# Performance work log

Measured on AMD Instinct MI355X. Metric: run time of the kernel, lower is better.

The kernel has to match this reference:

```python
import jax, jax.numpy as jnp
from jax import lax
import numpy as np

D_MODEL = 1024
BATCH = 32
SEQ = 2048
DEPTH = 1
DEC_BATCH = 16
DEC_SEQ = 16
PAST_LEN = 4096

CHUNK = 64
HEAD_DIM = 64
H_A = 8
H_B = 8
W_A = H_A * HEAD_DIM
W_B = H_B * HEAD_DIM
BAND_CHUNKS = 8
BAND_PAST = BAND_CHUNKS * CHUNK
BAND_LEN = BAND_PAST + CHUNK
MAX_REL = 128
Q_BLOCK = 128
PLE_DIM = 256
PEER_HEADS = 8
PEER_DK = 128
N_KEYS = 128
N_EXPERTS = N_KEYS * N_KEYS
PEER_TOPK = 16
PEER_TOKEN_BLOCK = 256
RMS_EPS = 1e-6
FORGET_BIAS_INIT = 3.0
IN_W = 3 * W_A + H_A + 3 * W_B + 2 * D_MODEL
IN_SPLITS = [int(s) for s in np.cumsum([W_A, W_A, W_A, H_A, W_B, W_B, W_B, D_MODEL])]


def rms_norm(x, g):
    xf = x.astype(jnp.float32)
    y = xf * lax.rsqrt(jnp.mean(xf * xf, axis=-1, keepdims=True) + RMS_EPS)
    return (y * g.astype(jnp.float32)).astype(x.dtype)


def mixer_projections(h, g_mix, w_in, b_f, qn_a, kn_a, qn_b, kn_b):
    B, T, _ = h.shape
    n1 = rms_norm(h, g_mix)
    z = n1 @ w_in
    qa, ka, va, fl, qb, kb, vb, ga, gb = jnp.split(z, IN_SPLITS, axis=-1)
    qa = rms_norm(qa.reshape(B, T, H_A, HEAD_DIM), qn_a)
    ka = rms_norm(ka.reshape(B, T, H_A, HEAD_DIM), kn_a)
    va = va.reshape(B, T, H_A, HEAD_DIM)
    qb = rms_norm(qb.reshape(B, T, H_B, HEAD_DIM), qn_b)
    kb = rms_norm(kb.reshape(B, T, H_B, HEAD_DIM), kn_b)
    vb = vb.reshape(B, T, H_B, HEAD_DIM)
    log_f = jax.nn.log_sigmoid(fl.astype(jnp.float32) + b_f.astype(jnp.float32))
    return qa, ka, va, log_f, qb, kb, vb, jax.nn.sigmoid(ga), jax.nn.sigmoid(gb)


def forgetting_attention_prompt(q, k, v, log_f):
    B, T, H, Dh = q.shape
    c = jnp.cumsum(log_f, axis=1)
    cT = c.transpose(0, 2, 1)
    nb = T // Q_BLOCK
    qb = q.reshape(B, nb, Q_BLOCK, H, Dh).transpose(1, 0, 2, 3, 4)
    cb = cT.reshape(B, H, nb, Q_BLOCK).transpose(2, 0, 1, 3)
    kpos = jnp.arange(T)
    scale = HEAD_DIM ** -0.5

    def block(args):
        i, qi, ci = args
        s = jnp.einsum('bqhd,bkhd->bhqk', qi, k).astype(jnp.float32) * scale
        s = s + ci[..., None] - cT[:, :, None, :]
        qpos = i * Q_BLOCK + jnp.arange(Q_BLOCK)
        s = jnp.where(kpos[None, :] <= qpos[:, None], s, -jnp.inf)
        p = jax.nn.softmax(s, axis=-1).astype(v.dtype)
        return jnp.einsum('bhqk,bkhd->bqhd', p, v)

    out = lax.map(block, (jnp.arange(nb), qb, cb))
    return out.transpose(1, 0, 2, 3, 4).reshape(B, T, H * Dh)


def forgetting_attention_sample(q, k_new, v_new, logf_new, k_cache, v_cache, logf_cache):
    B, n, H, Dh = q.shape
    P = k_cache.shape[1]
    k = jnp.concatenate([k_cache.astype(k_new.dtype), k_new], axis=1)
    v = jnp.concatenate([v_cache.astype(v_new.dtype), v_new], axis=1)
    c = jnp.cumsum(jnp.concatenate([logf_cache.astype(jnp.float32), logf_new], axis=1), axis=1)
    cT = c.transpose(0, 2, 1)
    s = jnp.einsum('bqhd,bkhd->bhqk', q, k).astype(jnp.float32) * (HEAD_DIM ** -0.5)
    s = s + cT[:, :, P:, None] - cT[:, :, None, :]
    mask = jnp.arange(P + n)[None, :] <= (P + jnp.arange(n))[:, None]
    s = jnp.where(mask, s, -jnp.inf)
    p = jax.nn.softmax(s, axis=-1).astype(v.dtype)
    return jnp.einsum('bhqk,bkhd->bqhd', p, v).reshape(B, n, H * Dh)


def rel_bias_lookup(rel_bias, rel):
    idx = jnp.clip(rel, -MAX_REL, MAX_REL) + MAX_REL
    return rel_bias[:, idx].astype(jnp.float32)


def chunk_band_prompt(q, k, v, rel_bias):
    B, T, H, Dh = q.shape
    nc = T // CHUNK
    kp = jnp.pad(k, ((0, 0), (BAND_PAST, 0), (0, 0), (0, 0)))
    vp = jnp.pad(v, ((0, 0), (BAND_PAST, 0), (0, 0), (0, 0)))
    qc = q.reshape(B, nc, CHUNK, H, Dh).transpose(1, 0, 2, 3, 4)
    i = jnp.arange(CHUNK)
    j = jnp.arange(BAND_LEN)
    bias = rel_bias_lookup(rel_bias, (j[None, :] - BAND_PAST) - i[:, None])
    scale = HEAD_DIM ** -0.5

    def chunk(args):
        c, qi = args
        kb = lax.dynamic_slice_in_dim(kp, c * CHUNK, BAND_LEN, axis=1)
        vb = lax.dynamic_slice_in_dim(vp, c * CHUNK, BAND_LEN, axis=1)
        s = jnp.einsum('bqhd,bkhd->bhqk', qi, kb).astype(jnp.float32) * scale + bias
        s = jnp.where(j >= BAND_PAST - c * CHUNK, s, -jnp.inf)
        p = jax.nn.softmax(s, axis=-1).astype(vb.dtype)
        return jnp.einsum('bhqk,bkhd->bqhd', p, vb)

    out = lax.map(chunk, (jnp.arange(nc), qc))
    return out.transpose(1, 0, 2, 3, 4).reshape(B, T, H * Dh)


def chunk_band_sample(q, k_new, v_new, k_cache, v_cache, rel_bias):
    B, n, H, Dh = q.shape
    L = k_cache.shape[1]
    k = jnp.concatenate([k_cache.astype(k_new.dtype), k_new], axis=1)
    v = jnp.concatenate([v_cache.astype(v_new.dtype), v_new], axis=1)
    i = jnp.arange(n)
    j = jnp.arange(L + n)
    bias = rel_bias_lookup(rel_bias, (j[None, :] - L) - i[:, None])
    s = jnp.einsum('bqhd,bkhd->bhqk', q, k).astype(jnp.float32) * (HEAD_DIM ** -0.5) + bias
    p = jax.nn.softmax(s, axis=-1).astype(v.dtype)
    return jnp.einsum('bhqk,bkhd->bqhd', p, v).reshape(B, n, H * Dh)


def peer_ffn(x, w_q, sub_keys, u, v):
    T, D = x.shape
    pad = (-T) % PEER_TOKEN_BLOCK
    xb = jnp.pad(x, ((0, pad), (0, 0))).reshape(-1, PEER_TOKEN_BLOCK, D)

    def block(xi):
        t = xi.shape[0]
        q = (xi @ w_q).reshape(t, PEER_HEADS, 2, PEER_DK // 2)
        s = jnp.einsum('thpc,hpnc->thpn', q, sub_keys).astype(jnp.float32)
        top_s, top_i = lax.top_k(s, PEER_TOPK)
        cand_s = (top_s[:, :, 0, :, None] + top_s[:, :, 1, None, :]).reshape(t, PEER_HEADS, PEER_TOPK * PEER_TOPK)
        cand_i = (top_i[:, :, 0, :, None] * N_KEYS + top_i[:, :, 1, None, :]).reshape(t, PEER_HEADS, PEER_TOPK * PEER_TOPK)
        best_s, pos = lax.top_k(cand_s, PEER_TOPK)
        idx = jnp.take_along_axis(cand_i, pos, axis=-1)
        g = jax.nn.softmax(best_s, axis=-1)
        hid = jax.nn.gelu(jnp.einsum('thkd,td->thk', u[idx], xi).astype(jnp.float32))
        wgt = (g * hid).astype(xi.dtype)
        return jnp.einsum('thk,thkd->td', wgt, v[idx])

    return lax.map(block, xb).reshape(-1, D)[:T]


def merge_and_channel(h, ya, yb, ga, gb, p_l, w_up_a, w_up_b, w_out, g_ffn, peer_wq, peer_subkeys,
                      peer_u, peer_v, g_ple, w_ple_gate, w_ple_proj):
    merged = ga * (ya @ w_up_a) + gb * (yb @ w_up_b)
    h = h + merged @ w_out
    B, T, D = h.shape
    n2 = rms_norm(h, g_ffn)
    h = h + peer_ffn(n2.reshape(B * T, D), peer_wq, peer_subkeys, peer_u, peer_v).reshape(B, T, D)
    gate = jax.nn.sigmoid(rms_norm(h, g_ple) @ w_ple_gate)
    return h + gate * (p_l @ w_ple_proj)


def setup_inputs(seed: int = 0) -> dict:
    key = jax.random.key(seed)
    ks = jax.random.split(key, 28)
    nrm = lambda k, shape, s=1.0: jax.random.normal(k, shape, jnp.float32) * s
    lb = min(BAND_PAST, PAST_LEN)
    return {
        "x_prompt": nrm(ks[0], (BATCH, SEQ, D_MODEL)),
        "x_sample": nrm(ks[1], (DEC_BATCH, DEC_SEQ, D_MODEL)),
        "cache_a_k": nrm(ks[2], (DEPTH, DEC_BATCH, PAST_LEN, H_A, HEAD_DIM)),
        "cache_a_v": nrm(ks[3], (DEPTH, DEC_BATCH, PAST_LEN, H_A, HEAD_DIM)),
        "cache_a_logf": jax.nn.log_sigmoid(nrm(ks[4], (DEPTH, DEC_BATCH, PAST_LEN, H_A)) + FORGET_BIAS_INIT),
        "cache_b_k": nrm(ks[5], (DEPTH, DEC_BATCH, lb, H_B, HEAD_DIM)),
        "cache_b_v": nrm(ks[6], (DEPTH, DEC_BATCH, lb, H_B, HEAD_DIM)),
        "p_prompt": nrm(ks[7], (DEPTH, BATCH, SEQ, PLE_DIM)),
        "p_sample": nrm(ks[8], (DEPTH, DEC_BATCH, DEC_SEQ, PLE_DIM)),
        "g_mix": 1.0 + nrm(ks[9], (DEPTH, D_MODEL), 0.02),
        "w_in": nrm(ks[10], (DEPTH, D_MODEL, IN_W), D_MODEL ** -0.5),
        "b_f": FORGET_BIAS_INIT + nrm(ks[11], (DEPTH, H_A), 0.1),
        "qn_a": 1.0 + nrm(ks[12], (DEPTH, HEAD_DIM), 0.02),
        "kn_a": 1.0 + nrm(ks[13], (DEPTH, HEAD_DIM), 0.02),
        "qn_b": 1.0 + nrm(ks[14], (DEPTH, HEAD_DIM), 0.02),
        "kn_b": 1.0 + nrm(ks[15], (DEPTH, HEAD_DIM), 0.02),
        "rel_bias_b": nrm(ks[16], (DEPTH, H_B, 2 * MAX_REL + 1), 0.1),
        "w_up_a": nrm(ks[17], (DEPTH, W_A, D_MODEL), W_A ** -0.5),
        "w_up_b": nrm(ks[18], (DEPTH, W_B, D_MODEL), W_B ** -0.5),
        "w_out": nrm(ks[19], (DEPTH, D_MODEL, D_MODEL), D_MODEL ** -0.5),
        "g_ffn": 1.0 + nrm(ks[20], (DEPTH, D_MODEL), 0.02),
        "peer_wq": nrm(ks[21], (DEPTH, D_MODEL, PEER_HEADS * PEER_DK), D_MODEL ** -0.5),
        "peer_subkeys": nrm(ks[22], (DEPTH, PEER_HEADS, 2, N_KEYS, PEER_DK // 2), (PEER_DK // 2) ** -0.5),
        "peer_u": nrm(ks[23], (DEPTH, N_EXPERTS, D_MODEL), D_MODEL ** -0.5),
        "peer_v": nrm(ks[24], (DEPTH, N_EXPERTS, D_MODEL), 0.25),
        "g_ple": 1.0 + nrm(ks[25], (DEPTH, D_MODEL), 0.02),
        "w_ple_gate": nrm(ks[26], (DEPTH, D_MODEL, D_MODEL), D_MODEL ** -0.5),
        "w_ple_proj": nrm(ks[27], (DEPTH, PLE_DIM, D_MODEL), PLE_DIM ** -0.5),
    }


def reference(x_prompt, x_sample, cache_a_k, cache_a_v, cache_a_logf, cache_b_k, cache_b_v, p_prompt, p_sample,
              g_mix, w_in, b_f, qn_a, kn_a, qn_b, kn_b, rel_bias_b, w_up_a, w_up_b, w_out, g_ffn,
              peer_wq, peer_subkeys, peer_u, peer_v, g_ple, w_ple_gate, w_ple_proj):
    hp, hs = x_prompt, x_sample
    akp, avp, afp, bkp, bvp = [], [], [], [], []
    aks, avs, afs, bks, bvs = [], [], [], [], []
    for l in range(DEPTH):
        proj = (g_mix[l], w_in[l], b_f[l], qn_a[l], kn_a[l], qn_b[l], kn_b[l])
        chan = (w_up_a[l], w_up_b[l], w_out[l], g_ffn[l], peer_wq[l], peer_subkeys[l], peer_u[l], peer_v[l],
                g_ple[l], w_ple_gate[l], w_ple_proj[l])
        qa, ka, va, lf, qb, kb, vb, ga, gb = mixer_projections(hp, *proj)
        ya = forgetting_attention_prompt(qa, ka, va, lf)
        yb = chunk_band_prompt(qb, kb, vb, rel_bias_b[l])
        hp = merge_and_channel(hp, ya, yb, ga, gb, p_prompt[l], *chan)
        akp.append(ka); avp.append(va); afp.append(lf)
        bkp.append(kb[:, -BAND_PAST:]); bvp.append(vb[:, -BAND_PAST:])
        qa, ka, va, lf, qb, kb, vb, ga, gb = mixer_projections(hs, *proj)
        ya = forgetting_attention_sample(qa, ka, va, lf, cache_a_k[l], cache_a_v[l], cache_a_logf[l])
        yb = chunk_band_sample(qb, kb, vb, cache_b_k[l], cache_b_v[l], rel_bias_b[l])
        hs = merge_and_channel(hs, ya, yb, ga, gb, p_sample[l], *chan)
        aks.append(ka); avs.append(va); afs.append(lf); bks.append(kb); bvs.append(vb)
    return (hp, hs,
            jnp.stack(akp), jnp.stack(avp), jnp.stack(afp), jnp.stack(bkp), jnp.stack(bvp),
# ... rest of the reference not shown
```

## Files before the change

### kernel.hip

```cpp
#include <hip/hip_runtime.h>
#include <hip/hip_cooperative_groups.h>
#include <cstdio>
namespace cg = cooperative_groups;

typedef unsigned short u16;
typedef unsigned int u32;
typedef short bf16x8 __attribute__((ext_vector_type(8)));
typedef short s16x4 __attribute__((ext_vector_type(4)));
typedef float f32x4 __attribute__((ext_vector_type(4)));
typedef unsigned int u32x4 __attribute__((ext_vector_type(4)));
typedef unsigned int u32x2 __attribute__((ext_vector_type(2)));
typedef __bf16 bf16x2_t __attribute__((ext_vector_type(2)));

#define DI __device__ __forceinline__
#define LAUNDER(x) asm volatile("" : "+v"(x))

constexpr int TP = 65536, TS = 256, TT = TP + TS;
constexpr float LOG2E = 1.4426950408889634f;
constexpr float EPS = 1e-6f;
constexpr float U_SCALE = 1024.f, V_SCALE = 128.f;

constexpr size_t O_AK_P = 67371008, O_AV_P = 100925440, O_AF_P = 134479872, O_BK_P = 135004160,
                 O_BV_P = 143392768, O_AK_S = 151781376, O_AV_S = 151912448, O_AF_S = 152043520,
                 O_BK_S = 152045568, O_BV_S = 152176640;
// ... 122 lines not shown
        r0a[i] = *(const u32x4*)(ap + (size_t)i * 32 * lda + ko);
        r0b[i] = *(const u32x4*)(bp + (size_t)i * 32 * ldb + ko);
      }
    }
    gemm_compute(As0, Bs0, acc, wm, wn, r, quad);
#pragma unroll
    for (int i = 0; i < 4; i++) {
      *(u32x4*)(As1 + lo + i * 32 * GSTR) = r1a[i];
      *(u32x4*)(Bs1 + lo + i * 32 * GSTR) = r1b[i];
    }
    __syncthreads();
    {
      const int ko = KOFF(kt + 3);
#pragma unroll
      for (int i = 0; i < 4; i++) {
        r1a[i] = *(const u32x4*)(ap + (size_t)i * 32 * lda + ko);
        r1b[i] = *(const u32x4*)(bp + (size_t)i * 32 * ldb + ko);
      }
    }
    gemm_compute(As1, Bs1, acc, wm, wn, r, quad);
  }
#pragma unroll
  for (int i = 0; i < 4; i++) {
    *(u32x4*)(As0 + lo + i * 32 * GSTR) = r0a[i];
    *(u32x4*)(Bs0 + lo + i * 32 * GSTR) = r0b[i];
  }
  __syncthreads();
  gemm_compute(As0, Bs0, acc, wm, wn, r, quad);
#pragma unroll
  for (int i = 0; i < 4; i++) {
    *(u32x4*)(As1 + lo + i * 32 * GSTR) = r1a[i];
    *(u32x4*)(Bs1 + lo + i * 32 * GSTR) = r1b[i];
  }
  __syncthreads();
  gemm_compute(As1, Bs1, acc, wm, wn, r, quad);
#undef KOFF
}

DI void zero_acc(f32x4 (&acc)[4][4]) {
#pragma unroll
  for (int i = 0; i < 4; i++)
#pragma unroll
    for (int j = 0; j < 4; j++) acc[i][j] = (f32x4){0.f, 0.f, 0.f, 0.f};
}

constexpr int CSTR = 132;
DI void stage_acc(const f32x4 (&acc)[4][4], float* Cs) {
  const int tid = threadIdx.x, lane = tid & 63, w = tid >> 6, wm = w >> 1, wn = w & 1, r = lane & 15, quad = lane >> 4;
  __syncthreads();
#pragma unroll
  for (int mi = 0; mi < 4; mi++)
#pragma unroll
    for (int ni = 0; ni < 4; ni++)
#pragma unroll
      for (int j = 0; j < 4; j++) Cs[(wm * 64 + mi * 16 + quad * 4 + j) * CSTR + wn * 64 + ni * 16 + r] = acc[mi][ni][j];
  __syncthreads();
}
DI u32x2 pack4(f32x4 v) { return (u32x2){pack2(v.x, v.y), pack2(v.z, v.w)}; }
DI f32x4 unpack4(u32x2 p) {
  return (f32x4){__uint_as_float(p.x << 16), __uint_as_float(p.x & 0xffff0000u), __uint_as_float(p.y << 16), __uint_as_float(p.y & 0xffff0000u)};
}

DI void transpose_tile(const float* __restrict__ W, int ldw, int K, const float* __restrict__ g, u16* __restrict__ dst,
                       int k0, int n0, int nsrc0, float* tile) {
  const int tid = threadIdx.x;
  __syncthreads();
  {
    const int ty = tid >> 4, tx = tid & 15;
#pragma unroll
    for (int i = 0; i < 4; i++) {
      int k = ty + i * 16;
      f32x4 v = *(const f32x4*)(W + (size_t)(k0 + k) * ldw + nsrc0 + tx * 4);
      float s = g ? g[k0 + k] : 1.f;
      tile[k * 65 + tx * 4 + 0] = v[0] * s;
      tile[k * 65 + tx * 4 + 1] = v[1] * s;
      tile[k * 65 + tx * 4 + 2] = v[2] * s;
      tile[k * 65 + tx * 4 + 3] = v[3] * s;
    }
  }
  __syncthreads();
  {
    const int n = tid >> 2, kc = (tid & 3) * 16;
    u32 pk[8];
#pragma unroll
    for (int i = 0; i < 8; i++) pk[i] = pack2(tile[(kc + 2 * i) * 65 + n], tile[(kc + 2 * i + 1) * 65 + n]);
    u16* d = dst + (size_t)(n0 + n) * K + k0 + kc;
    *(u32x4*)d = (u32x4){pk[0], pk[1], pk[2], pk[3]};
    *(u32x4*)(d + 8) = (u32x4){pk[4], pk[5], pk[6], pk[7]};
  }
}

DI void conv_unit(const float* __restrict__ src, u16* __restrict__ dst, size_t base, const float* __restrict__ colscale) {
  const int tid = threadIdx.x;
#pragma unroll
  for (int i = 0; i < 4; i++) {
    size_t e = base + (size_t)i * 1024 + tid * 4;
    f32x4 v = *(const f32x4*)(src + e);
    if (colscale) {
      f32x4 gg = *(const f32x4*)(colscale + (e & 1023));
      v = v * gg;
    }
    *(u32x2*)(dst + e) = (u32x2){pack2(v[0], v[1]), pack2(v[2], v[3])};
  }
}

DI void conv_unit_fp8(const float* __restrict__ src, unsigned char* __restrict__ dst, size_t base,
                      const float* __restrict__ colscale, float scale) {
  const int tid = threadIdx.x;
#pragma unroll
  for (int i = 0; i < 4; i++) {
    size_t e = base + (size_t)i * 1024 + tid * 4;
    f32x4 v = *(const f32x4*)(src + e);
    if (colscale) {
      f32x4 gg = *(const f32x4*)(colscale + (e & 1023));
      v = v * gg;
    }
    int w = __builtin_amdgcn_cvt_pk_fp8_f32(v[0] * scale, v[1] * scale, 0, false);
    w = __builtin_amdgcn_cvt_pk_fp8_f32(v[2] * scale, v[3] * scale, w, true);
    *(int*)(dst + (((e & 1023) >> 7) << 21) + ((e >> 10) << 7) + (e & 127)) = w;
  }
}

DI void phase0(const Params& P, char* smem) {
  const int tid = threadIdx.x, lane = tid & 63, w = tid >> 6;
  char* ws = P.ws;
  {
    float* tile = (float*)smem;
    constexpr int T_WIN = 16 * 80, T_UP = 8 * 16, T_SQ = 256, T_PP = 4 * 16;
    constexpr int NT = T_WIN + 2 * T_UP + 3 * T_SQ + T_PP;
    for (int t = blockIdx.x; t < NT; t += gridDim.x) {
      int u = t;
      if (u < T_WIN) {
        int kt = u / 80, nt = u % 80;
        int n0 = nt * 64;
        int ns = n0 < 1536 ? n0 : n0 + 8;
        transpose_tile(P.w_in, 5128, 1024, P.g_mix, (u16*)(ws + W_WIN), kt * 64, n0, ns, tile);
        continue;
      }
      u -= T_WIN;
      if (u < T_UP) { transpose_tile(P.w_up_a, 1024, 512, nullptr, (u16*)(ws + W_WUPA), (u / 16) * 64, (u % 16) * 64, (u % 16) * 64, tile); continue; }
      u -= T_UP;
      if (u < T_UP) { transpose_tile(P.w_up_b, 1024, 512, nullptr, (u16*)(ws + W_WUPB), (u / 16) * 64, (u % 16) * 64, (u % 16) * 64, tile); continue; }
      u -= T_UP;
      if (u < T_SQ) { transpose_tile(P.w_out, 1024, 1024, nullptr, (u16*)(ws + W_WOUT), (u / 16) * 64, (u % 16) * 64, (u % 16) * 64, tile); continue; }
      u -= T_SQ;
      if (u < T_SQ) { transpose_tile(P.peer_wq, 1024, 1024, P.g_ffn, (u16*)(ws + W_WQ), (u / 16) * 64, (u % 16) * 64, (u % 16) * 64, tile); continue; }
      u -= T_SQ;
      if (u < T_SQ) { transpose_tile(P.w_gate, 1024, 1024, P.g_ple, (u16*)(ws + W_WG), (u / 16) * 64, (u % 16) * 64, (u % 16) * 64, tile); continue; }
      u -= T_SQ;
      transpose_tile(P.w_proj, 1024, 256, nullptr, (u16*)(ws + W_WPP), (u / 16) * 64, (u % 16) * 64, (u % 16) * 64, tile);
    }
  }
  {
    constexpr int U_UB = 4096, U_VB = 4096, U_SK = 32, U_PP = 4096, U_PS = 16;
    constexpr int NU = U_UB + U_VB + U_SK + U_PP + U_PS;
    for (int t = blockIdx.x; t < NU; t += gridDim.x) {
      int u = t;
      if (u < U_UB) { conv_unit_fp8(P.peer_u, (unsigned char*)(ws + W_UB), (size_t)u * 4096, P.g_ffn, U_SCALE); continue; }
      u -= U_UB;
      if (u < U_VB) { conv_unit_fp8(P.peer_v, (unsigned char*)(ws + W_VB), (size_t)u * 4096, nullptr, V_SCALE); continue; }
      u -= U_VB;
      if (u < U_SK) { conv_unit(P.peer_sk, (u16*)(ws + W_SK), (size_t)u * 4096, nullptr); continue; }
      u -= U_SK;
      if (u < U_PP) { conv_unit(P.p_p, (u16*)(ws + W_PB), (size_t)u * 4096, nullptr); continue; }
      u -= U_PP;
      conv_unit(P.p_s, (u16*)(ws + W_PB) + (size_t)TP * 256, (size_t)u * 4096, nullptr);
    }
  }
  {
    float* wfl = (float*)smem;
    __syncthreads();
    for (int i = tid; i < 8192; i += 256) {
      int k = i >> 3, h = i & 7;
      wfl[h * 1024 + k] = P.g_mix[k] * P.w_in[(size_t)k * 5128 + 1536 + h];
    }
    __syncthreads();
    u16* XB = (u16*)(ws + W_XB);
    float* RS1 = (float*)(ws + W_RS1);
    for (int t = blockIdx.x * 4 + w; t < TT; t += gridDim.x * 4) {
      const float* xr = t < TP ? P.x_p + (size_t)t * 1024 : P.x_s + (size_t)(t - TP) * 1024;
      f32x4 v[4];
#pragma unroll
      for (int i = 0; i < 4; i++) v[i] = *(const f32x4*)(xr + i * 256 + lane * 4);
      float ss = 0.f;
#pragma unroll
      for (int i = 0; i < 4; i++) ss += v[i][0] * v[i][0] + v[i][1] * v[i][1] + v[i][2] * v[i][2] + v[i][3] * v[i][3];
      float dots[8];
#pragma unroll
      for (int h = 0; h < 8; h++) {
        float d = 0.f;
#pragma unroll
        for (int i = 0; i < 4; i++) {
          f32x4 wv = *(const f32x4*)(wfl + h * 1024 + i * 256 + lane * 4);
          d += v[i][0] * wv[0] + v[i][1] * wv[1] + v[i][2] * wv[2] + v[i][3] * wv[3];
        }
        dots[h] = d;
      }
      ss = wave_sum(ss);
#pragma unroll
      for (int h = 0; h < 8; h++) dots[h] = wave_sum(dots[h]);
      float rs = rsqrtf(ss * (1.f / 1024.f) + EPS);
#pragma unroll
      for (int i = 0; i < 4; i++)
        *(u32x2*)(XB + (size_t)t * 1024 + i * 256 + lane * 4) = (u32x2){pack2(v[i][0], v[i][1]), pack2(v[i][2], v[i][3])};
      if (lane == 0) RS1[t] = rs;
      float myd = dots[0];
#pragma unroll
      for (int h = 1; h < 8; h++) myd = (lane == h) ? dots[h] : myd;
      if (lane < 8) {
        float z = rs * myd + P.b_f[lane];
        float lf = fminf(z, 0.f) - log1pf(expf(-fabsf(z)));
        float* o = t < TP ? P.out + O_AF_P + (size_t)t * 8 : P.out + O_AF_S + (size_t)(t - TP) * 8;
        o[lane] = lf;
      }
    }
  }
}

DI void phase1_scans(const Params& P) {
  const int lane = threadIdx.x & 63;
  const int gw = blockIdx.x * 4 + (threadIdx.x >> 6), nw = gridDim.x * 4;
  float* CUMP = (float*)(P.ws + W_CUMP);
  float* CUMS = (float*)(P.ws + W_CUMS);
  for (int row = gw; row < 384; row += nw) {
    float carry = 0.f;
    if (row < 256) {
      int b = row >> 3, h = row & 7;
      const float* src = P.out + O_AF_P + (size_t)b * 2048 * 8 + h;
      for (int p0 = 0; p0 < 2048; p0 += 64) {
        float v = src[(size_t)(p0 + lane) * 8];
#pragma unroll
        for (int o = 1; o < 64; o <<= 1) { float n = __shfl_up(v, o); if (lane >= o) v += n; }
        v += carry;
        CUMP[(size_t)row * 2048 + p0 + lane] = v * LOG2E;
        carry = __shfl(v, 63);
      }
    } else {
      int rr = row - 256;
      int b = rr >> 3, h = rr & 7;
      const float* src = P.caf + (size_t)b * 4096 * 8 + h;
      for (int p0 = 0; p0 < 4096; p0 += 64) {
        float v = src[(size_t)(p0 + lane) * 8];
#pragma unroll
        for (int o = 1; o < 64; o <<= 1) { float n = __shfl_up(v, o); if (lane >= o) v += n; }
        v += carry;
        CUMS[(size_t)rr * 4112 + p0 + lane] = v * LOG2E;
        carry = __shfl(v, 63);
      }
      {
        float v = lane < 16 ? P.out[O_AF_S + (size_t)(b * 16 + lane) * 8 + h] : 0.f;
#pragma unroll
        for (int o = 1; o < 64; o <<= 1) { float n = __shfl_up(v, o); if (lane >= o) v += n; }
        v += carry;
        if (lane < 16) CUMS[(size_t)rr * 4112 + 4096 + lane] = v * LOG2E;
      }
    }
  }
}

DI void phase1_tile(const Params& P, int mt, int nt, char* smem) {
  const int tid = threadIdx.x, lane = tid & 63, w = tid >> 6, wm = w >> 1, wn = w & 1, r = lane & 15, quad = lane >> 4;
  const int m0 = mt * 128, n0 = nt * 128;
  char* ws = P.ws;
  f32x4 acc[4][4];
  zero_acc(acc);
  gemm_mainloop((const u16*)(ws + W_XB) + (size_t)m0 * 1024, 1024, (const u16*)(ws + W_WIN) + (size_t)n0 * 1024, 1024, 1024,
                (u16*)smem, acc);
  float* Cs = (float*)smem;
  stage_acc(acc, Cs);
  const bool sample = m0 >= TP;
  const int c4 = tid & 31, rsub = tid >> 5;
  const float* RS1 = (const float*)(ws + W_RS1) + m0;
  if (n0 < 3072) {
    const int seg = n0 >> 9, hc = n0 & 511;
    const bool normed = (seg != 2 && seg != 5);
    const float* gain = seg == 0 ? P.qn_a : seg == 1 ? P.kn_a : seg == 3 ? P.qn_b : P.kn_b;
    const float qs = (seg == 0 || seg == 3) ? 0.125f * LOG2E : 1.f;
    f32x4 gn = (f32x4){1.f, 1.f, 1.f, 1.f};
    if (normed) gn = *(const f32x4*)(gain + (c4 & 15) * 4) * qs;
    u16* dp = (u16*)(ws + W_QKV + (size_t)seg * SZ_HALF) + (size_t)m0 * 512 + hc + c4 * 4;
    float* op = nullptr;
    if (seg == 1 || seg == 2) {
      op = sample ? P.out + (seg == 1 ? O_AK_S : O_AV_S) + (size_t)(m0 - TP) * 512 : P.out + (seg == 1 ? O_AK_P : O_AV_P) + (size_t)m0 * 512;
    } else if (seg == 4 || seg == 5) {
      if (sample) op = P.out + (seg == 4 ? O_BK_S : O_BV_S) + (size_t)(m0 - TP) * 512;
      else if ((m0 & 2047) >= 1536) op = P.out + (seg == 4 ? O_BK_P : O_BV_P) + ((size_t)(m0 >> 11) * 512 + ((m0 & 2047) - 1536)) * 512;
    }
    if (op) op += hc + c4 * 4;
#pragma unroll 4
    for (int p = 0; p < 16; p++) {
      const int row = p * 8 + rsub;
      f32x4 v = *(const f32x4*)(Cs + row * CSTR + c4 * 4) * RS1[row];
      if (normed) {
        float ss = v.x * v.x + v.y * v.y + v.z * v.z + v.w * v.w;
        ss += __shfl_xor(ss, 1);
        ss += __shfl_xor(ss, 2);
        ss += __shfl_xor(ss, 4);
        ss += __shfl_xor(ss, 8);
        v = v * gn * rsqrtf(ss * (1.f / 64.f) + EPS);
      }
      *(u32x2*)(dp + (size_t)row * 512) = pack4(v);
      if (op) __builtin_nontemporal_store(v, (f32x4*)(op + (size_t)row * 512));
    }
  } else {
    u16* dp = (n0 < 4096 ? (u16*)(ws + W_GA) + (n0 - 3072) : (u16*)(ws + W_GB) + (n0 - 4096)) + (size_t)m0 * 1024 + c4 * 4;
#pragma unroll 4
    for (int p = 0; p < 16; p++) {
      const int row = p * 8 + rsub;
      f32x4 v = *(const f32x4*)(Cs + row * CSTR + c4 * 4) * RS1[row];
      v = (f32x4){sigmoidf_(v.x), sigmoidf_(v.y), sigmoidf_(v.z), sigmoidf_(v.w)};
      *(u32x2*)(dp + (size_t)row * 1024) = pack4(v);
    }
  }
}

constexpr int ASTR = 72;
constexpr int ASTAGE = 2 * 64 * ASTR * 2 + 256;
constexpr int TAB_OFF = 2 * ASTAGE;
struct AttnState { f32x4 o[4]; float m, l; };

// ... 623 lines not shown
    const u32x4 xB0 = *(const u32x4*)(H1B + (size_t)t1 * 1024), xB1 = *(const u32x4*)(H1B + (size_t)t1 * 1024 + 8);
    const int t2 = TOK(i + 2);
    eA0 = *(const u32x4*)(IDX + (size_t)t2 * 128);
    eA1 = *(const u32x4*)(IDX + (size_t)t2 * 128 + 8);
    b1_compute(RA, xA0, xA1, PH + (size_t)t0 * 128, c, true);
    gather_rows(RA, U8, lofs, eA0, eA1);
    xA0 = *(const u32x4*)(H1B + (size_t)t2 * 1024);
    xA1 = *(const u32x4*)(H1B + (size_t)t2 * 1024 + 8);
    const int t3 = TOK(i + 3);
    eB0 = *(const u32x4*)(IDX + (size_t)t3 * 128);
    eB1 = *(const u32x4*)(IDX + (size_t)t3 * 128 + 8);
    b1_compute(RB, xB0, xB1, PH + (size_t)t1 * 128, c, i + 1 < n);
    t0 = t2;
    t1 = t3;
  }
}

DI void phase6w(const Params& P) {
  const int lane = threadIdx.x & 63;
  const int gw = blockIdx.x * 4 + (threadIdx.x >> 6), nw = gridDim.x * 4;
  char* ws = P.ws;
  float* G = (float*)(ws + W_G);
  const float* SSQ2 = (const float*)(ws + W_SSQ2);
  for (int t = gw; t < TT; t += nw) {
    float ssq = lane < 8 ? SSQ2[(size_t)t * 16 + lane] : 0.f;
    float h0 = 0.f, h1v = 0.f;
    {
      const u16* ph = (const u16*)(ws + W_XB) + (size_t)t * 128 + lane;
#pragma unroll
      for (int xs = 0; xs < 8; xs++) { h0 += bf2f(ph[(size_t)xs * (SZ_PH / 2)]); h1v += bf2f(ph[(size_t)xs * (SZ_PH / 2) + 64]); }
    }
    const float g0 = G[(size_t)t * 128 + lane];
    const float g1 = G[(size_t)t * 128 + 64 + lane];
    const float rs2 = rsqrtf(wave_sum(ssq) * (1.f / 1024.f) + EPS);
    const float w0 = g0 * gelu_tanh(rs2 * (1.f / U_SCALE) * h0) * (1.f / V_SCALE);
    const float w1 = g1 * gelu_tanh(rs2 * (1.f / U_SCALE) * h1v) * (1.f / V_SCALE);
    u16* wrow = (u16*)(G + (size_t)t * 128);
    wrow[(lane & 7) * 16 + (lane >> 3)] = f2bf(w0);
    wrow[(lane & 7) * 16 + 8 + (lane >> 3)] = f2bf(w1);
  }
}

DI void b2_compute(const RowSet& R, u32x4 w0, u32x4 w1, u16* hb, float* sq, int g, int lane, bool valid) {
  const u32 hraw = *(const u32*)hb;
  const u32 wv[8] = {w0.x, w0.y, w0.z, w0.w, w1.x, w1.y, w1.z, w1.w};
  float o[16];
#pragma unroll
  for (int i = 0; i < 16; i++) o[i] = 0.f;
#pragma unroll
  for (int i = 0; i < 16; i++) {
    u32 r0 = R.r[i].x, r1 = R.r[i].y, r2 = R.r[i].z, r3 = R.r[i].w;
    asm volatile("" : "+v"(r0), "+v"(r1), "+v"(r2), "+v"(r3) : "v"(o[0]), "v"(o[15]));
    const float wgt = (i & 1) ? __uint_as_float(wv[i >> 1] & 0xffff0000u) : __uint_as_float(wv[i >> 1] << 16);
    axpy4_fp8(r0, wgt, o[0], o[1], o[2], o[3]);
    axpy4_fp8(r1, wgt, o[4], o[5], o[6], o[7]);
    axpy4_fp8(r2, wgt, o[8], o[9], o[10], o[11]);
    axpy4_fp8(r3, wgt, o[12], o[13], o[14], o[15]);
  }
#pragma unroll
  for (int i = 0; i < 8; i++) { float keep = (g & 4) ? o[i + 8] : o[i]; float send = (g & 4) ? o[i] : o[i + 8]; o[i] = keep + __shfl_xor(send, 32); }
#pragma unroll
  for (int i = 0; i < 4; i++) { float keep = (g & 2) ? o[i + 4] : o[i]; float send = (g & 2) ? o[i] : o[i + 4]; o[i] = keep + __shfl_xor(send, 16); }
#pragma unroll
  for (int i = 0; i < 2; i++) { float keep = (g & 1) ? o[i + 2] : o[i]; float send = (g & 1) ? o[i] : o[i + 2]; o[i] = keep + __shfl_xor(send, 8); }
  const float a0 = __uint_as_float(hraw << 16) + o[0], a1 = __uint_as_float(hraw & 0xffff0000u) + o[1];
  const float ss = wave_sum(a0 * a0 + a1 * a1);
  if (valid) {
    *(u32*)hb = pack2(a0, a1);
    if (lane == 0) *sq = ss;
  }
}
DI void phase6b2(const Params& P) {
  const int lane = threadIdx.x & 63, g = lane >> 3, c = lane & 7, w = threadIdx.x >> 6;
  const int x = blockIdx.x & 7;
  const int wg = (blockIdx.x >> 3) * 4 + w, nwg = (gridDim.x >> 3) * 4;
  char* ws = P.ws;
  const int col = x * 128 + c * 16 + 2 * (g & 1) + 4 * ((g >> 1) & 1) + 8 * ((g >> 2) & 1);
  u16* H1B = (u16*)(ws + W_QKV + SZ_ACT) + col;
  const unsigned char* V8 = (const unsigned char*)(ws + W_VB) + ((size_t)x << 21);
  const u32 lofs = c * 16;
  const u16* IDX = (const u16*)(ws + W_IDX) + g * 16;
  const u16* WG = (const u16*)(ws + W_G) + g * 16;
  float* SSQ3 = (float*)(ws + W_SSQ3) + x;
  const int n = (TT - wg + nwg - 1) / nwg;
  int t0 = TOK(0), t1 = TOK(1);
  u32x4 eA0 = *(const u32x4*)(IDX + (size_t)t0 * 128), eA1 = *(const u32x4*)(IDX + (size_t)t0 * 128 + 8);
  u32x4 eB0 = *(const u32x4*)(IDX + (size_t)t1 * 128), eB1 = *(const u32x4*)(IDX + (size_t)t1 * 128 + 8);
  RowSet RA, RB;
  gather_rows(RA, V8, lofs, eA0, eA1);
  u32x4 wA0 = *(const u32x4*)(WG + (size_t)t0 * 256), wA1 = *(const u32x4*)(WG + (size_t)t0 * 256 + 8);
#pragma unroll 1
  for (int i = 0; i < n; i += 2) {
    gather_rows(RB, V8, lofs, eB0, eB1);
    const u32x4 wB0 = *(const u32x4*)(WG + (size_t)t1 * 256), wB1 = *(const u32x4*)(WG + (size_t)t1 * 256 + 8);
    const int t2 = TOK(i + 2);
    eA0 = *(const u32x4*)(IDX + (size_t)t2 * 128);
    eA1 = *(const u32x4*)(IDX + (size_t)t2 * 128 + 8);
    b2_compute(RA, wA0, wA1, H1B + (size_t)t0 * 1024, SSQ3 + (size_t)t0 * 8, g, lane, true);
    gather_rows(RA, V8, lofs, eA0, eA1);
    wA0 = *(const u32x4*)(WG + (size_t)t2 * 256);
    wA1 = *(const u32x4*)(WG + (size_t)t2 * 256 + 8);
    const int t3 = TOK(i + 3);
    eB0 = *(const u32x4*)(IDX + (size_t)t3 * 128);
    eB1 = *(const u32x4*)(IDX + (size_t)t3 * 128 + 8);
    b2_compute(RB, wB0, wB1, H1B + (size_t)t1 * 1024, SSQ3 + (size_t)t1 * 8, g, lane, i + 1 < n);
    t0 = t2;
    t1 = t3;
  }
#undef TOK
}

DI void phase7_tile(const Params& P, int mt, int nt, char* smem) {
  const int tid = threadIdx.x, lane = tid & 63, w = tid >> 6, wm = w >> 1, wn = w & 1, r = lane & 15, quad = lane >> 4;
  const int m0 = mt * 128, n0 = nt * 128;
  char* ws = P.ws;
  const u16* H2B = (const u16*)(ws + W_QKV + SZ_ACT);
  const u16* PB = (const u16*)(ws + W_PB);
  const float* SSQ3 = (const float*)(ws + W_SSQ3);
  float* rs_s = (float*)(smem + RS_OFF);
  __syncthreads();
  if (tid < 128) {
    float q = 0.f;
#pragma unroll
    for (int i = 0; i < 8; i++) q += SSQ3[(size_t)(m0 + tid) * 8 + i];
    rs_s[tid] = rsqrtf(q * (1.f / 1024.f) + EPS);
  }
  u16* PJ = (u16*)(ws + W_QKV);
  f32x4 acc[4][4];
  zero_acc(acc);
  gemm_mainloop(PB + (size_t)m0 * 256, 256, (const u16*)(ws + W_WPP) + (size_t)n0 * 256, 256, 256, (u16*)smem, acc);
  float* Cs = (float*)smem;
  const int c4 = tid & 31, rsub = tid >> 5;
  const size_t tofs = (size_t)m0 * 1024 + n0 + c4 * 4;
  stage_acc(acc, Cs);
#pragma unroll 4
  for (int p = 0; p < 16; p++) {
    const int row = p * 8 + rsub;
    *(u32x2*)(PJ + tofs + (size_t)row * 1024) = pack4(*(const f32x4*)(Cs + row * CSTR + c4 * 4));
  }
  zero_acc(acc);
  gemm_mainloop(H2B + (size_t)m0 * 1024, 1024, (const u16*)(ws + W_WG) + (size_t)n0 * 1024, 1024, 1024, (u16*)smem, acc);
  stage_acc(acc, Cs);
#pragma unroll 4
  for (int p = 0; p < 16; p++) {
    const int row = p * 8 + rsub;
    const f32x4 v = *(const f32x4*)(Cs + row * CSTR + c4 * 4) * rs_s[row];
    const f32x4 pj = unpack4(*(const u32x2*)(PJ + tofs + (size_t)row * 1024));
    const f32x4 h2 = unpack4(*(const u32x2*)(H2B + tofs + (size_t)row * 1024));
    const f32x4 gate = (f32x4){sigmoidf_(v.x), sigmoidf_(v.y), sigmoidf_(v.z), sigmoidf_(v.w)};
    __builtin_nontemporal_store(h2 + gate * pj, (f32x4*)(P.out + tofs + (size_t)row * 1024));
  }
}

#define GEMM_TILES(NT, FN)                                                              \
  {                                                                                     \
    for (int t = blockIdx.x; t < 2 * (NT); t += gridDim.x) FN(P, 512 + t / (NT), t % (NT), smem); \
    const int x_ = blockIdx.x & 7, bpx_ = gridDim.x >> 3;                               \
    constexpr int NG_ = (NT) / 8;                                                       \
    for (int s_ = blockIdx.x >> 3; s_ < 64 * 8 * NG_; s_ += bpx_) {                     \
      const int R_ = s_ >> 6, q_ = s_ & 63;                                             \
      const int mg_ = R_ / NG_, ng_ = R_ % NG_;                                         \
      FN(P, ((mg_ * 8 + (q_ >> 3)) << 3) + x_, ng_ * 8 + (q_ & 7), smem);               \
    }                                                                                   \
  }

DI unsigned xcc_id() { return (unsigned)__builtin_amdgcn_s_getreg((3 << 11) | 20) & 0xFu; }
DI void grid_barrier(unsigned* bar, int k, const unsigned* st) {
  asm volatile("s_waitcnt vmcnt(0)" ::: "memory");
  __syncthreads();
  if (threadIdx.x == 0) {
    const unsigned nloc = st[0], nx = st[1], x = st[2];
    unsigned* slot = bar + k * BAR_SLOT;
    const unsigned old = __hip_atomic_fetch_add(slot + x * 64, 1u, __ATOMIC_RELAXED, __HIP_MEMORY_SCOPE_AGENT);
    if (old + 1u == nloc) {
      __builtin_amdgcn_fence(__ATOMIC_RELEASE, "agent");
      asm volatile("s_waitcnt vmcnt(0)" ::: "memory");
      __hip_atomic_fetch_add(slot + 16 * 64, 1u, __ATOMIC_RELAXED, __HIP_MEMORY_SCOPE_AGENT);
    }
    unsigned spins = 0;
    while (__hip_atomic_load(slot + 16 * 64, __ATOMIC_RELAXED, __HIP_MEMORY_SCOPE_AGENT) < nx) {
      __builtin_amdgcn_s_sleep(1);
      if (++spins > (1u << 24)) break;
    }
    __builtin_amdgcn_fence(__ATOMIC_ACQUIRE, "agent");
    asm volatile("s_waitcnt vmcnt(0)" ::: "memory");
  }
  __syncthreads();
}

__global__ void __launch_bounds__(256, 2) fwd_megakernel(Params P) {
  __shared__ __attribute__((aligned(16))) char smem[SMEM_BYTES];
  cg::grid_group grid = cg::this_grid();
  unsigned* bar = (unsigned*)(P.ws + W_BAR);
  __shared__ unsigned bst[4];
  unsigned* census = bar + 16 * BAR_SLOT;
  if (threadIdx.x == 0) {
    bst[2] = xcc_id();
    __hip_atomic_fetch_add(census + bst[2] * 64, 1u, __ATOMIC_RELAXED, __HIP_MEMORY_SCOPE_AGENT);
  }
  phase0(P, smem);
  if (P.out == nullptr) grid.sync();
  if (threadIdx.x == 0) {
    unsigned spins = 0;
    for (;;) {
      unsigned sum = 0, nx = 0, mine = 0;
      for (unsigned j = 0; j < 16; j++) {
        const unsigned c = __hip_atomic_load(census + j * 64, __ATOMIC_RELAXED, __HIP_MEMORY_SCOPE_AGENT);
        sum += c; nx += c ? 1u : 0u; mine = (j == bst[2]) ? c : mine;
      }
      bst[0] = mine; bst[1] = nx;
      if (sum == gridDim.x || ++spins > (1u << 22)) break;
      __builtin_amdgcn_s_sleep(1);
    }
  }
  __syncthreads();
  grid_barrier(bar, 15, bst);
  phase1_scans(P);
  GEMM_TILES(40, phase1_tile)
  grid_barrier(bar, 0, bst);
  phase2(P, smem);
  grid_barrier(bar, 1, bst);
  GEMM_TILES(8, phase3_tile)
  grid_barrier(bar, 2, bst);
  GEMM_TILES(8, phase4_tile)
  grid_barrier(bar, 3, bst);
  GEMM_TILES(8, phase5_tile)
  grid_barrier(bar, 4, bst);
  for (int t = blockIdx.x; t < TT / 64; t += gridDim.x) phase6a_unit(P, t, smem);
  grid_barrier(bar, 5, bst);
  phase6b1(P);
  grid_barrier(bar, 6, bst);
  phase6w(P);
  grid_barrier(bar, 7, bst);
  phase6b2(P);
  grid_barrier(bar, 8, bst);
  GEMM_TILES(8, phase7_tile)
}

extern "C" void kernel_launch(void* const* d_in, const int* in_sizes, int n_in, void* d_out, int out_size, void* d_ws,
                              size_t ws_size, hipStream_t stream) {
  static int grid_blocks = 0;
  if (!grid_blocks) {
    int dev = 0, cus = 0, per_cu = 0;
    hipGetDevice(&dev);
    hipDeviceGetAttribute(&cus, hipDeviceAttributeMultiprocessorCount, dev);
    hipOccupancyMaxActiveBlocksPerMultiprocessor(&per_cu, fwd_megakernel, 256, 0);
    if (per_cu > 2) per_cu = 2;
    if (per_cu < 1) per_cu = 1;
    grid_blocks = cus * per_cu;
  }
  if (ws_size < W_END) { fprintf(stderr, "workspace too small: %zu < %zu\n", ws_size, (size_t)W_END); return; }
  Params p{};
  const float** pf = (const float**)&p;
  for (int i = 0; i < 28; i++) pf[i] = (const float*)d_in[i];
  p.out = (float*)d_out;
  p.ws = (char*)d_ws;
  hipMemsetAsync((char*)d_ws + W_BAR, 0, BAR_BYTES, stream);
  void* args[] = {&p};
  hipError_t e = hipLaunchCooperativeKernel((void*)fwd_megakernel, dim3(grid_blocks), dim3(256), args, 0, stream);
  if (e != hipSuccess) fprintf(stderr, "cooperative launch failed: %s (grid %d)\n", hipGetErrorString(e), grid_blocks);
}
```

Measured before the change: 4.850 ms.

## Defer PEER weight and PLE input conversions into later GEMM phases

Moves the fp8 conversion of the PEER u/v tables and the bf16 conversion of the per-layer embeddings out of the prologue. They now run after the phase 1, 3 and 4 GEMM tile loops, each before the next grid barrier, on blocks beyond a skip count. The aim is to fill idle time of blocks that finish their GEMM tiles early, so the prologue gets shorter. The risk is that blocks carrying the conversion work stretch those barriers. Correctness depends on the consumers (phase 6 and phase 7) reading the converted data only after the barriers that follow.

```diff
diff --git a/kernel.hip b/kernel.hip
--- a/kernel.hip
+++ b/kernel.hip
@@ -298,20 +298,7 @@
     }
   }
   {
-    constexpr int U_UB = 4096, U_VB = 4096, U_SK = 32, U_PP = 4096, U_PS = 16;
-    constexpr int NU = U_UB + U_VB + U_SK + U_PP + U_PS;
-    for (int t = blockIdx.x; t < NU; t += gridDim.x) {
-      int u = t;
-      if (u < U_UB) { conv_unit_fp8(P.peer_u, (unsigned char*)(ws + W_UB), (size_t)u * 4096, P.g_ffn, U_SCALE); continue; }
-      u -= U_UB;
-      if (u < U_VB) { conv_unit_fp8(P.peer_v, (unsigned char*)(ws + W_VB), (size_t)u * 4096, nullptr, V_SCALE); continue; }
-      u -= U_VB;
-      if (u < U_SK) { conv_unit(P.peer_sk, (u16*)(ws + W_SK), (size_t)u * 4096, nullptr); continue; }
-      u -= U_SK;
-      if (u < U_PP) { conv_unit(P.p_p, (u16*)(ws + W_PB), (size_t)u * 4096, nullptr); continue; }
-      u -= U_PP;
-      conv_unit(P.p_s, (u16*)(ws + W_PB) + (size_t)TP * 256, (size_t)u * 4096, nullptr);
-    }
+    for (int t = blockIdx.x; t < 32; t += gridDim.x) conv_unit(P.peer_sk, (u16*)(ws + W_SK), (size_t)t * 4096, nullptr);
   }
   {
     float* wfl = (float*)smem;
@@ -1241,6 +1228,22 @@
   }
 }
 
+DI void late_convert(const Params& P, int kind, int skip) {
+  if ((int)blockIdx.x < skip) return;
+  const int nb = gridDim.x - skip, b = blockIdx.x - skip;
+  char* ws = P.ws;
+  if (kind == 0) {
+    for (int t = b; t < 4096; t += nb) conv_unit_fp8(P.peer_u, (unsigned char*)(ws + W_UB), (size_t)t * 4096, P.g_ffn, U_SCALE);
+  } else if (kind == 1) {
+    for (int t = b; t < 4096; t += nb) conv_unit_fp8(P.peer_v, (unsigned char*)(ws + W_VB), (size_t)t * 4096, nullptr, V_SCALE);
+  } else {
+    for (int t = b; t < 4096 + 16; t += nb) {
+      if (t < 4096) conv_unit(P.p_p, (u16*)(ws + W_PB), (size_t)t * 4096, nullptr);
+      else conv_unit(P.p_s, (u16*)(ws + W_PB) + (size_t)TP * 256, (size_t)(t - 4096) * 4096, nullptr);
+    }
+  }
+}
+
 #define GEMM_TILES(NT, FN)                                                              \
   {                                                                                     \
     for (int t = blockIdx.x; t < 2 * (NT); t += gridDim.x) FN(P, 512 + t / (NT), t % (NT), smem); \
@@ -1306,12 +1309,15 @@
   grid_barrier(bar, 15, bst);
   phase1_scans(P);
   GEMM_TILES(40, phase1_tile)
+  late_convert(P, 0, 80);
   grid_barrier(bar, 0, bst);
   phase2(P, smem);
   grid_barrier(bar, 1, bst);
   GEMM_TILES(8, phase3_tile)
+  late_convert(P, 1, 16);
   grid_barrier(bar, 2, bst);
   GEMM_TILES(8, phase4_tile)
+  late_convert(P, 2, 16);
   grid_barrier(bar, 3, bst);
   GEMM_TILES(8, phase5_tile)
   grid_barrier(bar, 4, bst);
```

Measured after the change: 4.844 ms. About the same (-0.1%).
